# Optimization experiments

Measured on AMD Instinct MI355X. Metric: run time of the kernel, lower is better.

Reference implementation:

```python
import jax, jax.numpy as jnp
from jax import lax

D_MODEL = 1024
BATCH = 32
SEQ = 256
DEPTH = 2
DEC_BATCH = 8
DEC_SEQ = 1024
PAST_LEN = 256

GRID_W = 64
Q_BLOCK = 128
CHUNK = 128
HEAD_DIM = 64
ATTN_W = D_MODEL // 2
N_HEADS = ATTN_W // HEAD_DIM
N_KV_HEADS = N_HEADS // 4
KV_W = N_KV_HEADS * HEAD_DIM
LRU_W = D_MODEL // 4
LRU_BLOCKS = 4
LRU_BW = LRU_W // LRU_BLOCKS
CONV_W = 4
RG_C = 8.0
MLP_W = D_MODEL // 4
MLP_GROUPS = 4
MLP_GW = MLP_W // MLP_GROUPS
MIX_W = ATTN_W + LRU_W + MLP_W
IN_W = ATTN_W + 2 * KV_W + 2 * LRU_W + 2 * MLP_W
SPLITS = (ATTN_W, ATTN_W + KV_W, ATTN_W + 2 * KV_W,
          ATTN_W + 2 * KV_W + LRU_W, ATTN_W + 2 * KV_W + 2 * LRU_W)
D_FF = 4 * D_MODEL
ROPE_THETA = 10000.0
ALPHA = (2 * DEPTH) ** 0.25
BETA = (8 * DEPTH) ** -0.25
EPS = 1e-6


def _layernorm(x, g, b):
    xf = x.astype(jnp.float32)
    mu = jnp.mean(xf, -1, keepdims=True)
    var = jnp.mean(jnp.square(xf - mu), -1, keepdims=True)
    return ((xf - mu) * lax.rsqrt(var + EPS) * g + b).astype(x.dtype)


def _rmsnorm(x, g):
    xf = x.astype(jnp.float32)
    return (xf * lax.rsqrt(jnp.mean(xf * xf, -1, keepdims=True) + EPS) * g).astype(x.dtype)


def _axial_rope(x):
    L = x.shape[1]
    rows = L // GRID_W
    pos_row = jnp.repeat(jnp.arange(rows), GRID_W).astype(jnp.float32)
    pos_col = jnp.tile(jnp.arange(GRID_W), rows).astype(jnp.float32)
    n_f = HEAD_DIM // 4
    inv = ROPE_THETA ** (-jnp.arange(n_f, dtype=jnp.float32) / n_f)
    ang = jnp.concatenate([pos_row[:, None] * inv, pos_col[:, None] * inv], -1)
    cos = jnp.cos(ang)[None, :, None, :]
    sin = jnp.sin(ang)[None, :, None, :]
    x1 = x[..., 0::2].astype(jnp.float32)
    x2 = x[..., 1::2].astype(jnp.float32)
    o = jnp.stack([x1 * cos - x2 * sin, x1 * sin + x2 * cos], -1)
    return o.reshape(x.shape).astype(x.dtype)


def _block_attention(q, k, v):
    B, Lq = q.shape[:2]
    G = N_HEADS // N_KV_HEADS
    nb = Lq // Q_BLOCK
    qb = q.reshape(B, nb, Q_BLOCK, N_KV_HEADS, G, HEAD_DIM).transpose(1, 0, 2, 3, 4, 5)
    scale = HEAD_DIM ** -0.5

    def one_block(qblk):
        s = jnp.einsum('bqkgd,btkd->bkgqt', qblk, k).astype(jnp.float32) * scale
        p = jax.nn.softmax(s, axis=-1).astype(v.dtype)
        return jnp.einsum('bkgqt,btkd->bqkgd', p, v)

    o = lax.map(one_block, qb)
    return o.transpose(1, 0, 2, 3, 4, 5).reshape(B, Lq, ATTN_W)


def _dwconv(x, w, b):
    L = x.shape[1]
    left = (CONV_W - 1) // 2
    right = CONV_W - 1 - left
    xp = jnp.pad(x, ((0, 0), (left, right), (0, 0)))
    return sum(xp[:, j:j + L] * w[j] for j in range(CONV_W)) + b


def _rglru_dir(x, wa, ba, wx, bx, lam, h0):
    B, L, _ = x.shape
    xb = x.reshape(B, L, LRU_BLOCKS, LRU_BW)
    r = jax.nn.sigmoid((jnp.einsum('blnc,ncd->blnd', xb, wa).reshape(B, L, LRU_W) + ba).astype(jnp.float32))
    i = jax.nn.sigmoid((jnp.einsum('blnc,ncd->blnd', xb, wx).reshape(B, L, LRU_W) + bx).astype(jnp.float32))
    log_a = -RG_C * jax.nn.softplus(-lam.astype(jnp.float32)) * r
    a = jnp.exp(log_a)
    u = jnp.sqrt(-jnp.expm1(2.0 * log_a)) * i * x.astype(jnp.float32)

    def combine(e1, e2):
        a1, b1 = e1
        a2, b2 = e2
        return a1 * a2, a2 * b1 + b2

    A, Bc = lax.associative_scan(combine, (a, u), axis=1)
    h = A * h0.astype(jnp.float32)[:, None, :] + Bc
    return h, h[:, -1]


def _rglru_bidir(x, lp, h0):
    hf, sf = _rglru_dir(x, lp['wa'][0], lp['ba'][0], lp['wx'][0], lp['bx'][0], lp['lam'][0], h0[:, 0])
    hb, sb = _rglru_dir(jnp.flip(x, 1), lp['wa'][1], lp['ba'][1], lp['wx'][1], lp['bx'][1],
                        lp['lam'][1], h0[:, 1])
    y = (hf + jnp.flip(hb, 1)).astype(x.dtype)
    return y, jnp.stack([sf, sb], 1).astype(x.dtype)


def _chunk_gmlp(zm, lp):
    z = jax.nn.gelu(zm)
    u, v = z[..., :MLP_W], z[..., MLP_W:]
    v = _layernorm(v, lp['mlp_g'], lp['mlp_b'])
    B, L, _ = v.shape
    vb = v.reshape(B, L // CHUNK, CHUNK, MLP_GROUPS, MLP_GW)
    s = jnp.einsum('gpq,bnqgc->bnpgc', lp['ws'], vb) + lp['bs'].T[None, None, :, :, None]
    return u * s.reshape(B, L, MLP_W)


def _mixer(h, lp, ctx):
    B, L, _ = h.shape
    z = h @ lp['w_in']
    q, k, v, xr, gr, zm = jnp.split(z, SPLITS, axis=-1)
    q = _rmsnorm(q.reshape(B, L, N_HEADS, HEAD_DIM), lp['q_g'])
    k = _rmsnorm(k.reshape(B, L, N_KV_HEADS, HEAD_DIM), lp['k_g'])
    v = v.reshape(B, L, N_KV_HEADS, HEAD_DIM)
    if ctx is None:
        attn = _block_attention(q, k, v)
        h0 = jnp.zeros((B, 2, LRU_W), h.dtype)
    else:
        ck, cv, cs = ctx
        keys = jnp.concatenate([ck, _axial_rope(k)], axis=1)
        vals = jnp.concatenate([cv, v], axis=1)
        attn = _block_attention(_axial_rope(q), keys, vals)
        h0 = cs
    xc = _dwconv(xr, lp['conv_w'], lp['conv_b'])
    y_lru, s_fin = _rglru_bidir(xc, lp, h0)
    y_lru = y_lru * jax.nn.gelu(gr)
    y_mlp = _chunk_gmlp(zm, lp)
    out = jnp.concatenate([attn, y_lru, y_mlp], axis=-1) @ lp['w_out']
    return out, k, v, s_fin


def _layer(x, mod, lp, ctx):
    sh1, sc1, g1, sh2, sc2, g2 = jnp.split(mod, 6, axis=-1)
    out, k, v, s = _mixer(x * (1 + sc1) + sh1, lp, ctx)
    x = _layernorm(ALPHA * x + g1 * out, lp['ln1_g'], lp['ln1_b'])
    hff = x * (1 + sc2) + sh2
    f = jnp.square(jax.nn.relu(hff @ lp['w_ff1'] + lp['b_ff1'])) @ lp['w_ff2'] + lp['b_ff2']
    x = _layernorm(ALPHA * x + g2 * f, lp['ln2_g'], lp['ln2_b'])
    return x, k, v, s


def setup_inputs(seed: int = 0) -> dict:
    key = jax.random.key(seed)
    ks = jax.random.split(key, 40)
    nrm = lambda i, shape, s: jax.random.normal(ks[i], shape, jnp.float32) * s
    a8 = jax.random.uniform(ks[20], (DEPTH, 2, LRU_W), jnp.float32, 0.9, 0.999)
    sig = a8 ** (1.0 / RG_C)
    lam = jnp.log(sig) - jnp.log1p(-sig)
    return {
        "x_prompt": nrm(0, (BATCH, SEQ, D_MODEL), 1.0),
        "x_sample": nrm(1, (DEC_BATCH, DEC_SEQ, D_MODEL), 1.0),
        "c": nrm(2, (DEC_BATCH, D_MODEL), 1.0),
        "cache_k": nrm(3, (DEC_BATCH, DEPTH, PAST_LEN, N_KV_HEADS, HEAD_DIM), 1.0),
        "cache_v": nrm(4, (DEC_BATCH, DEPTH, PAST_LEN, N_KV_HEADS, HEAD_DIM), 1.0),
        "state_lru": nrm(5, (DEC_BATCH, DEPTH, 2, LRU_W), 0.5),
        "c_ctx": nrm(6, (D_MODEL,), 1.0),
        "w_ada": nrm(7, (DEPTH, D_MODEL, 6 * D_MODEL), 0.5 * D_MODEL ** -0.5),
        "b_ada": nrm(8, (DEPTH, 6 * D_MODEL), 0.02),
        "w_in": nrm(9, (DEPTH, D_MODEL, IN_W), D_MODEL ** -0.5),
        "q_norm_g": 1.0 + nrm(10, (DEPTH, HEAD_DIM), 0.02),
        "k_norm_g": 1.0 + nrm(11, (DEPTH, HEAD_DIM), 0.02),
        "conv_w": nrm(12, (DEPTH, CONV_W, LRU_W), CONV_W ** -0.5),
        "conv_b": nrm(13, (DEPTH, LRU_W), 0.02),
        "lru_wa": nrm(14, (DEPTH, 2, LRU_BLOCKS, LRU_BW, LRU_BW), LRU_BW ** -0.5),
        "lru_ba": nrm(15, (DEPTH, 2, LRU_W), 0.02),
        "lru_wx": nrm(16, (DEPTH, 2, LRU_BLOCKS, LRU_BW, LRU_BW), LRU_BW ** -0.5),
        "lru_bx": nrm(17, (DEPTH, 2, LRU_W), 0.02),
        "lru_lam": lam,
        "mlp_norm_g": 1.0 + nrm(18, (DEPTH, MLP_W), 0.02),
        "mlp_norm_b": nrm(19, (DEPTH, MLP_W), 0.02),
        "mlp_ws": nrm(21, (DEPTH, MLP_GROUPS, CHUNK, CHUNK), 0.5 * CHUNK ** -0.5),
        "mlp_bs": 1.0 + nrm(22, (DEPTH, MLP_GROUPS, CHUNK), 0.02),
        "w_out": nrm(23, (DEPTH, MIX_W, D_MODEL), BETA * MIX_W ** -0.5),
        "ln1_g": 1.0 + nrm(24, (DEPTH, D_MODEL), 0.02),
        "ln1_b": nrm(25, (DEPTH, D_MODEL), 0.02),
        "w_ff1": nrm(26, (DEPTH, D_MODEL, D_FF), D_MODEL ** -0.5),
        "b_ff1": nrm(27, (DEPTH, D_FF), 0.02),
        "w_ff2": nrm(28, (DEPTH, D_FF, D_MODEL), BETA * D_FF ** -0.5),
        "b_ff2": nrm(29, (DEPTH, D_MODEL), 0.02),
        "ln2_g": 1.0 + nrm(30, (DEPTH, D_MODEL), 0.02),
        "ln2_b": nrm(31, (DEPTH, D_MODEL), 0.02),
    }


def reference(x_prompt, x_sample, c, cache_k, cache_v, state_lru, c_ctx, w_ada, b_ada, w_in,
              q_norm_g, k_norm_g, conv_w, conv_b, lru_wa, lru_ba, lru_wx, lru_bx, lru_lam,
              mlp_norm_g, mlp_norm_b, mlp_ws, mlp_bs, w_out, ln1_g, ln1_b, w_ff1, b_ff1,
              w_ff2, b_ff2, ln2_g, ln2_b):
    y_prompt = x_prompt
    y_sample = x_sample
    new_k, new_v, new_s = [], [], []
    for l in range(DEPTH):
        lp = dict(w_in=w_in[l], q_g=q_norm_g[l], k_g=k_norm_g[l], conv_w=conv_w[l], conv_b=conv_b[l],
                  wa=lru_wa[l], ba=lru_ba[l], wx=lru_wx[l], bx=lru_bx[l], lam=lru_lam[l],
                  mlp_g=mlp_norm_g[l], mlp_b=mlp_norm_b[l], ws=mlp_ws[l], bs=mlp_bs[l],
                  w_out=w_out[l], ln1_g=ln1_g[l], ln1_b=ln1_b[l], w_ff1=w_ff1[l], b_ff1=b_ff1[l],
                  w_ff2=w_ff2[l], b_ff2=b_ff2[l], ln2_g=ln2_g[l], ln2_b=ln2_b[l])
        mod_ctx = (jax.nn.silu(c_ctx) @ w_ada[l] + b_ada[l])[None, None, :]
        mod_lat = (jax.nn.silu(c) @ w_ada[l] + b_ada[l])[:, None, :]
        y_prompt, k_l, v_l, s_l = _layer(y_prompt, mod_ctx, lp, None)
        new_k.append(k_l)
        new_v.append(v_l)
        new_s.append(s_l)
        y_sample, _, _, _ = _layer(y_sample, mod_lat, lp,
                                   (cache_k[:, l], cache_v[:, l], state_lru[:, l]))
    new_cache_k = jnp.stack(new_k, axis=1)
    new_cache_v = jnp.stack(new_v, axis=1)
    new_state_lru = jnp.stack(new_s, axis=1)
    return (y_prompt, y_sample, new_cache_k, new_cache_v, new_state_lru)
```

## Files before the change

### kernel.hip

```cpp
#include <hip/hip_runtime.h>
#include <hip/hip_cooperative_groups.h>
#include <cstdio>
#include <cstdint>
namespace cg = cooperative_groups;

#ifndef MULTI_LAUNCH
#define MULTI_LAUNCH 0
#endif

typedef unsigned short bf16_t;
using bf16x8 = __attribute__((ext_vector_type(8))) short;
using f32x4 = __attribute__((ext_vector_type(4))) float;
#define DEV __device__ __forceinline__
#define VTID ((int)(threadIdx.x & 255))
#define VBID ((int)(blockIdx.x * 2 + (threadIdx.x >> 8)))
#define VNB ((int)(gridDim.x * 2))

constexpr int MT = 16384;
constexpr int NPHASE = 18;
constexpr size_t OFF_YK = 16777216, OFF_YV = OFF_YK + 2097152, OFF_ST = OFF_YV + 2097152;
constexpr float ALPHA = 1.41421356237f;
constexpr float QSCALE = 0.125f * 1.4426950408889634f;
constexpr int SMEM_BYTES = 131072;

// ... 713 lines not shown
#pragma unroll
      for (int jn = 0; jn < 4; ++jn)
#pragma unroll
        for (int s = 0; s < 2; ++s) kf[jn][s] = *(const bf16x8*)(Ks + (jn * 16 + c15) * 72 + s * 32 + q * 8);
      __builtin_amdgcn_sched_barrier(0);
#pragma unroll
      for (int jn = 0; jn < 4; ++jn)
#pragma unroll
        for (int t = 0; t < 2; ++t) s4[t][jn] = mfma16(kf[jn][0], qf[t][0], f32x4{0.f, 0.f, 0.f, 0.f});
#pragma unroll
      for (int jn = 0; jn < 4; ++jn)
#pragma unroll
        for (int t = 0; t < 2; ++t) s4[t][jn] = mfma16(kf[jn][1], qf[t][1], s4[t][jn]);
      __builtin_amdgcn_sched_barrier(0);
    }
    U8 vf[4][2];
#pragma unroll
    for (int jn = 0; jn < 4; ++jn)
#pragma unroll
      for (int ks = 0; ks < 2; ++ks) vf[jn][ks].u = *(const uint4*)(Vs + (jn * 16 + c15) * 136 + ks * 32 + q * 8);
    __builtin_amdgcn_sched_barrier(0);
    U8 pb[2][2];
#pragma unroll
    for (int t = 0; t < 2; ++t) {
      float mx = s4[t][0][0];
#pragma unroll
      for (int jn = 0; jn < 4; ++jn)
#pragma unroll
        for (int r = 0; r < 4; ++r) mx = fmaxf(mx, s4[t][jn][r]);
      mx = fmaxf(mx, __shfl_xor(mx, 16)); mx = fmaxf(mx, __shfl_xor(mx, 32));
      const float mnew = fmaxf(mrow[t], mx);
      const float alpha = __builtin_amdgcn_exp2f(mrow[t] - mnew);
      mrow[t] = mnew;
      float ls = 0.f;
#pragma unroll
      for (int jn = 0; jn < 4; ++jn)
#pragma unroll
        for (int r = 0; r < 4; ++r) { const float pv = __builtin_amdgcn_exp2f(s4[t][jn][r] - mnew); s4[t][jn][r] = pv; ls += pv; }
      lrow[t] = lrow[t] * alpha + ls;
#pragma unroll
      for (int jn = 0; jn < 4; ++jn) { o[t][jn][0] *= alpha; o[t][jn][1] *= alpha; o[t][jn][2] *= alpha; o[t][jn][3] *= alpha; }
#pragma unroll
      for (int ks = 0; ks < 2; ++ks) {
        pb[t][ks].w[0] = pack2(s4[t][2 * ks][0], s4[t][2 * ks][1]); pb[t][ks].w[1] = pack2(s4[t][2 * ks][2], s4[t][2 * ks][3]);
        pb[t][ks].w[2] = pack2(s4[t][2 * ks + 1][0], s4[t][2 * ks + 1][1]); pb[t][ks].w[3] = pack2(s4[t][2 * ks + 1][2], s4[t][2 * ks + 1][3]);
      }
    }
#pragma unroll
    for (int ks = 0; ks < 2; ++ks)
#pragma unroll
      for (int jn = 0; jn < 4; ++jn)
#pragma unroll
        for (int t = 0; t < 2; ++t) o[t][jn] = mfma16(vf[jn][ks].v, pb[t][ks].v, o[t][jn]);
    if (kt + 1 < nkt) {
      ATT_STORE(cur ^ 1);
      if (kt + 2 < nkt) ATT_LOAD(kt + 2);
    }
    __syncthreads();
  }
#undef ATT_LOAD
#undef ATT_STORE
  float* mrg = (float*)(sm + 73728) + (size_t)(qg * 64 + lane) * 37;
  float lt[2];
#pragma unroll
  for (int t = 0; t < 2; ++t) { float a = lrow[t]; a += __shfl_xor(a, 16); a += __shfl_xor(a, 32); lt[t] = a; }
  if (kh == 1) {
#pragma unroll
    for (int t = 0; t < 2; ++t) {
      mrg[t * 18 + 0] = mrow[t]; mrg[t * 18 + 1] = lt[t];
#pragma unroll
      for (int jn = 0; jn < 4; ++jn)
#pragma unroll
        for (int r = 0; r < 4; ++r) mrg[t * 18 + 2 + jn * 4 + r] = o[t][jn][r];
    }
  }
  __syncthreads();
  if (kh == 0) {
#pragma unroll
    for (int t = 0; t < 2; ++t) {
      const float m1 = mrg[t * 18 + 0], l1 = mrg[t * 18 + 1];
      const float mm = fmaxf(mrow[t], m1);
      const float a0 = __builtin_amdgcn_exp2f(mrow[t] - mm), a1 = __builtin_amdgcn_exp2f(m1 - mm);
      const float inv = 1.f / (a0 * lt[t] + a1 * l1);
      const float c0 = a0 * inv, c1 = a1 * inv;
      bf16_t* orow = p.abuf + (size_t)(mq + t * 16 + c15) * 1024 + h * 64 + q * 4;
#pragma unroll
      for (int jn = 0; jn < 4; ++jn) {
        const float x0 = c0 * o[t][jn][0] + c1 * mrg[t * 18 + 2 + jn * 4 + 0], x1 = c0 * o[t][jn][1] + c1 * mrg[t * 18 + 2 + jn * 4 + 1];
        const float x2 = c0 * o[t][jn][2] + c1 * mrg[t * 18 + 2 + jn * 4 + 2], x3 = c0 * o[t][jn][3] + c1 * mrg[t * 18 + 2 + jn * 4 + 3];
        uint2 ov; ov.x = pack2(x0, x1); ov.y = pack2(x2, x3);
        *(uint2*)(orow + jn * 16) = ov;
      }
    }
  }
  __syncthreads();
}

DEV void gmlp_item(const Params& p, int l, int it, char* smem) {
  const int tid = VTID, lane = tid & 63, w = tid >> 6, q = lane >> 4, c15 = lane & 15;
  const int chunk = it >> 2, g = it & 3, m0 = chunk * 128;
  bf16_t* vt = (bf16_t*)smem;
  const float* wsg = p.mlp_ws + (size_t)(l * 4 + g) * 16384;
  float4 wa[2][4][2];
#pragma unroll
  for (int nt = 0; nt < 2; ++nt)
#pragma unroll
    for (int s = 0; s < 4; ++s) {
      const float* ap = wsg + ((2 * w + nt) * 16 + c15) * 128 + s * 32 + q * 8;
      wa[nt][s][0] = *(const float4*)ap; wa[nt][s][1] = *(const float4*)(ap + 4);
    }
  uint4 vin[4];
#pragma unroll
  for (int i = 0; i < 4; ++i) { const int id = tid + 256 * i; vin[i] = *(const uint4*)(p.zf + (size_t)(m0 + (id >> 3)) * 1792 + 1536 + g * 64 + (id & 7) * 8); }
#pragma unroll
  for (int i = 0; i < 4; ++i) {
    const int id = tid + 256 * i, qq = id >> 3, cc = id & 7;
    U8 v; v.u = vin[i];
#pragma unroll
    for (int j = 0; j < 8; ++j) vt[(cc * 8 + j) * 136 + qq] = v.h[j];
  }
  __syncthreads();
  f32x4 acc[4][2];
#pragma unroll
  for (int mt = 0; mt < 4; ++mt)
#pragma unroll
    for (int nt = 0; nt < 2; ++nt) acc[mt][nt] = f32x4{0.f, 0.f, 0.f, 0.f};
#pragma unroll
  for (int s = 0; s < 4; ++s) {
    bf16x8 af[4];
#pragma unroll
    for (int mt = 0; mt < 4; ++mt) af[mt] = *(const bf16x8*)(vt + (mt * 16 + c15) * 136 + s * 32 + q * 8);
#pragma unroll
    for (int nt = 0; nt < 2; ++nt) {
      U8 bb;
      bb.w[0] = pack2(wa[nt][s][0].x, wa[nt][s][0].y); bb.w[1] = pack2(wa[nt][s][0].z, wa[nt][s][0].w);
      bb.w[2] = pack2(wa[nt][s][1].x, wa[nt][s][1].y); bb.w[3] = pack2(wa[nt][s][1].z, wa[nt][s][1].w);
#pragma unroll
      for (int mt = 0; mt < 4; ++mt) acc[mt][nt] = mfma16(af[mt], bb.v, acc[mt][nt]);
    }
  }
#pragma unroll
  for (int nt = 0; nt < 2; ++nt) {
    const int pp = (2 * w + nt) * 16 + c15;
    const size_t m = m0 + pp;
    const float bsv = p.mlp_bs[(l * 4 + g) * 128 + pp];
#pragma unroll
    for (int mt = 0; mt < 4; ++mt) {
      const int c = mt * 16 + q * 4;
      const uint2 uu = *(const uint2*)(p.zf + m * 1792 + 1280 + g * 64 + c);
      const float u0 = gelu_t(__uint_as_float(uu.x << 16)), u1 = gelu_t(__uint_as_float(uu.x & 0xffff0000u)), u2 = gelu_t(__uint_as_float(uu.y << 16)), u3 = gelu_t(__uint_as_float(uu.y & 0xffff0000u));
      uint2 o; o.x = pack2(u0 * (acc[mt][nt][0] + bsv), u1 * (acc[mt][nt][1] + bsv)); o.y = pack2(u2 * (acc[mt][nt][2] + bsv), u3 * (acc[mt][nt][3] + bsv));
      *(uint2*)(p.abuf + m * 1024 + 768 + g * 64 + c) = o;
    }
  }
  __syncthreads();
}

DEV void lru_apply_item(const Params& p, int l, int ti2) {
  const int C = VTID;
  const int ti = ti2 >> 1, th = (ti2 & 1) * 32;
  const int m0 = ti * 64;
  int ms, L, b; bool lat = m0 >= 8192;
  if (!lat) { ms = m0 & ~255; L = 256; b = m0 >> 8; } else { ms = 8192 + ((m0 - 8192) & ~1023); L = 1024; b = (m0 - 8192) >> 10; }
  const int k = (m0 - ms) >> 6, nt = L >> 6;
  const float* PCf = p.au; const float* HLf = p.au + (size_t)MT * 256;
  const float* PCb = p.au + (size_t)2 * MT * 256; const float* HLb = p.au + (size_t)3 * MT * 256;
  float cf = lat ? p.state_lru[((size_t)(b * 2 + l) * 2 + 0) * 256 + C] : 0.f;
  float cb = lat ? p.state_lru[((size_t)(b * 2 + l) * 2 + 1) * 256 + C] : 0.f;
  {
    float pc[15], hl[15];
#pragma unroll
    for (int i = 0; i < 15; ++i) {
      const bool act = i < k;
      const size_t e = (size_t)(ms + 64 * i + 63) * 256 + C;
      pc[i] = act ? PCf[e] : 1.f; hl[i] = act ? HLf[e] : 0.f;
    }
#pragma unroll
    for (int i = 0; i < 15; ++i) cf = pc[i] * cf + hl[i];
  }
  {
    float pc[15], hl[15];
#pragma unroll
    for (int i = 0; i < 15; ++i) {
      const int tix = nt - 1 - i;
      const bool act = tix > k;
      const size_t e = (size_t)(ms + 64 * tix) * 256 + C;
      pc[i] = act ? PCb[e] : 1.f; hl[i] = act ? HLb[e] : 0.f;
    }
#pragma unroll
    for (int i = 0; i < 15; ++i) cb = pc[i] * cb + hl[i];
  }
  float hf_last = 0.f, hb_first = 0.f;
#pragma unroll 16
  for (int t = th; t < th + 32; ++t) {
    const size_t m = m0 + t;
    const float hf = PCf[m * 256 + C] * cf + HLf[m * 256 + C];
    const float hb = PCb[m * 256 + C] * cb + HLb[m * 256 + C];
    const float g = gelu_t(bf2f(p.zf[m * 1792 + 1024 + C]));
    p.abuf[m * 1024 + 512 + C] = f2bf((hf + hb) * g);
    if (t == 0) hb_first = hb;
    if (t == 63) hf_last = hf;
  }
  if (!lat) {
    if (k == nt - 1 && th == 32) p.out[OFF_ST + ((size_t)(b * 2 + l) * 2 + 0) * 256 + C] = hf_last;
    if (k == 0 && th == 0) p.out[OFF_ST + ((size_t)(b * 2 + l) * 2 + 1) * 256 + C] = hb_first;
  }
}

DEV void mixer_phase(const Params& p, int l, char* smem_raw, char* smem) {
  {
    const int x = blockIdx.x & 7, j = blockIdx.x >> 3;
#pragma unroll 1
    for (int k = 0; k < 4; ++k) attn_item(p, l, ((k >> 1) << 9) + 64 * x + j + 32 * (k & 1), smem_raw);
  }
  {
    const int x = blockIdx.x & 7, lh = (blockIdx.x >> 3) * 2 + (threadIdx.x >> 8);
    lru_apply_item(p, l, (own_row(x, (lh >> 1) * 64) >> 6) * 2 + (lh & 1));
    gmlp_item(p, l, (own_row(x, (lh >> 2) * 128) >> 7) * 4 + (lh & 3), smem);
  }
}

DEV void prep_phase_full(const Params& p, int l, char* smem) {
  {
    const int xcd = blockIdx.x & 7, lh = (blockIdx.x >> 3) * 2 + (threadIdx.x >> 8);
#pragma unroll 1
    for (int k = 0; k < 2; ++k) { const int li = lh + 64 * k; lru_gate_item(p, l, (own_row(xcd, (li >> 2) * 64) >> 6) * 4 + (li & 3), smem); }
  }
  const int lane = threadIdx.x & 63, mstride = gridDim.x * 8;
  int vm = blockIdx.x * 8 + (threadIdx.x >> 6);
  const int coff = lane < 32 ? 512 + lane * 8 : 1536 + (lane - 32) * 8;
  uint4 n1 = *(const uint4*)(p.zf + (size_t)xrow(vm) * 1792 + coff);
  uint4 n2 = *(const uint4*)(p.zf + (size_t)xrow((vm + mstride < MT) ? vm + mstride : vm) * 1792 + coff);
  for (; vm < MT; vm += mstride) {
    const uint4 c = n1; n1 = n2;
    const int mn = xrow((vm + 2 * mstride < MT) ? vm + 2 * mstride : vm);
    n2 = *(const uint4*)(p.zf + (size_t)mn * 1792 + coff);
    prep_token_row(p, l, xrow(vm), lane, c);
  }
}


#define XB_TMO      128
#define XB_XCNT(j)  (256  + 64 * (j))
#define XB_XSUB(j)  (1280 + 64 * (j))
#define XB_XGEN(j)  (2304 + 64 * (j))
#define XB_TOP      3328
#define XB_TOPGEN   3392
#define XCD_BAR_WORDS 3456
#define XB_SPIN_CAP (1u << 18)
#define LAS __attribute__((address_space(3)))
DEV unsigned xb_ld(unsigned* p) { return __hip_atomic_load(p, __ATOMIC_RELAXED, __HIP_MEMORY_SCOPE_AGENT); }
DEV unsigned xb_add(unsigned* p, unsigned v) { return __hip_atomic_fetch_add(p, v, __ATOMIC_RELAXED, __HIP_MEMORY_SCOPE_AGENT); }
DEV unsigned xb_xcc_id() { return (unsigned)__builtin_amdgcn_s_getreg((3 << 11) | 20) & 0xFu; }
#define XB_SPIN(cond, bar) do { unsigned _sp = 0; while (cond) { __builtin_amdgcn_s_sleep(1); \
    if ((++_sp & 255u) == 0u) { if (xb_ld(&(bar)[XB_TMO])) break; if (_sp > XB_SPIN_CAP) { atomicAdd(&(bar)[XB_TMO], 1u); break; } } } } while (0)
struct XcdBarrier { unsigned* bar; unsigned x; volatile LAS unsigned* st; };
DEV XcdBarrier xcd_barrier_post(unsigned* bar, volatile LAS unsigned* st) {
  XcdBarrier b; b.bar = bar; b.x = xb_xcc_id(); b.st = st;
  if (threadIdx.x == 0) (void)xb_add(&bar[XB_XCNT(b.x)], 1u);
  return b;
}
DEV void xcd_barrier_complete(unsigned* bar, unsigned x, unsigned& nloc, unsigned& nx) {
  const unsigned G = gridDim.x * gridDim.y * gridDim.z;
  unsigned sum, cnt, mine, sp = 0u;
  for (;;) {
    sum = 0u; cnt = 0u; mine = 0u;
#pragma unroll
    for (unsigned j = 0; j < 16; ++j) { const unsigned c = xb_ld(&bar[XB_XCNT(j)]); sum += c; cnt += (c > 0u) ? 1u : 0u; mine = (j == x) ? c : mine; }
    if (sum == G) break;
    __builtin_amdgcn_s_sleep(1);
    if ((++sp & 255u) == 0u) { if (xb_ld(&bar[XB_TMO])) break; if (sp > XB_SPIN_CAP) { atomicAdd(&bar[XB_TMO], 1u); break; } }
  }
  nloc = mine > 0u ? mine : 1u; nx = cnt > 0u ? cnt : 1u;
}
DEV void xcd_barrier(const XcdBarrier& b) {
  asm volatile("s_waitcnt vmcnt(0)" ::: "memory");
  __syncthreads();
  if (threadIdx.x == 0) {
    unsigned* bar = b.bar;
    __builtin_amdgcn_s_waitcnt(0);
    unsigned nloc = b.st[0], nx = b.st[1];
    if (nloc == 0u) { xcd_barrier_complete(bar, b.x, nloc, nx); b.st[0] = nloc; b.st[1] = nx; }
    const unsigned old = xb_add(&bar[XB_XSUB(b.x)], 1u);
    const unsigned gen = old / nloc;
    if (old + 1u == (gen + 1u) * nloc) {
      __builtin_amdgcn_fence(__ATOMIC_RELEASE, "agent");
      asm volatile("s_waitcnt vmcnt(0)" ::: "memory");
      const unsigned og = xb_add(&bar[XB_TOP], 1u);
      const unsigned tg = og / nx;
      if (og + 1u == (tg + 1u) * nx) xb_add(&bar[XB_TOPGEN], 1u);
      else XB_SPIN(xb_ld(&bar[XB_TOPGEN]) == tg, bar);
      __builtin_amdgcn_fence(__ATOMIC_ACQUIRE, "agent");
      xb_add(&bar[XB_XGEN(b.x)], 1u);
      asm volatile("s_waitcnt vmcnt(0)" ::: "memory");
    } else {
      XB_SPIN(xb_ld(&bar[XB_XGEN(b.x)]) == gen, bar);
      __builtin_amdgcn_fence(__ATOMIC_ACQUIRE, "agent");
      asm volatile("s_waitcnt vmcnt(0)" ::: "memory");
    }
  }
  __syncthreads();
}

#define PH(i, call) if (ph_lo <= (i) && (i) < ph_hi) { if ((i) > ph_lo) xcd_barrier(xb); call; }
#define LAYER(l, b) \
  PH(b + 0, ln_mod_phase(p, l, l == 0 ? 0 : 1)) \
  PH(b + 1, gemm_phase<1>(p, l, p.abuf, p.wt_in + (size_t)l * 1792 * 1024, 1792, 1024, (LAS3 unsigned char*)smem_raw)) \
  PH(b + 2, prep_phase_full(p, l, smem)) \
  PH(b + 3, mixer_phase(p, l, smem_raw, smem)) \
  PH(b + 4, gemm_phase<2>(p, l, p.abuf, p.wt_out + (size_t)l * 1024 * 1024, 1024, 1024, (LAS3 unsigned char*)smem_raw)) \
  PH(b + 5, ln_mod_phase(p, l, 2)) \
  PH(b + 6, gemm_phase<3>(p, l, p.abuf, p.wt_ff1 + (size_t)l * 4096 * 1024, 4096, 1024, (LAS3 unsigned char*)smem_raw)) \
  PH(b + 7, gemm_phase<4>(p, l, p.zf, p.wt_ff2 + (size_t)l * 1024 * 4096, 1024, 4096, (LAS3 unsigned char*)smem_raw))

__global__ void __launch_bounds__(512, 2) mega_kernel(Params p, int ph_lo, int ph_hi) {
  extern __shared__ __attribute__((aligned(16))) char smem_raw[];
  char* smem = smem_raw + (threadIdx.x >> 8) * 65536;
  __shared__ uint4 xb_words;
  if (threadIdx.x == 0) xb_words = make_uint4(0u, 0u, 0u, 0u);
  __syncthreads();
  XcdBarrier xb = xcd_barrier_post(p.bar, (volatile LAS unsigned*)&xb_words);
  if (ph_hi > 1000) { cg::grid_group grid = cg::this_grid(); grid.sync(); }
  PH(0, phase0(p, smem))
  LAYER(0, 1)
  LAYER(1, 9)
  PH(17, ln_mod_phase(p, 1, 3))
}

extern "C" void kernel_launch(void* const* d_in, const int* in_sizes, int n_in, void* d_out, int out_size, void* d_ws, size_t ws_size,
                              hipStream_t stream) {
  static int grid_blocks = 0;
  if (!grid_blocks) {
    int dev = 0, cus = 0, per_cu = 0;
    hipGetDevice(&dev);
    hipDeviceGetAttribute(&cus, hipDeviceAttributeMultiprocessorCount, dev);
    hipFuncSetAttribute((const void*)mega_kernel, hipFuncAttributeMaxDynamicSharedMemorySize, SMEM_BYTES);
    hipOccupancyMaxActiveBlocksPerMultiprocessor(&per_cu, (const void*)mega_kernel, 512, SMEM_BYTES);
    if (per_cu < 1) per_cu = 1;
    if (per_cu > 1) per_cu = 1;
    grid_blocks = cus * per_cu;
  }
  Params p{};
  const float** pin = (const float**)&p;
  for (int i = 0; i < 32; ++i) pin[i] = (const float*)d_in[i];
  p.out = (float*)d_out;
  char* ws = (char*)d_ws;
  size_t off = 0;
  p.bar = (unsigned*)(ws + off); off += 16384;
  p.rstat = (float*)(ws + off); off += (size_t)MT * 2 * 4;
  p.kb_lat = (bf16_t*)(ws + off); off += (size_t)2 * 8 * 2 * 1280 * 64 * 2;
  p.vt_lat = (bf16_t*)(ws + off); off += (size_t)2 * 8 * 2 * 1280 * 64 * 2;
  p.kb_ctx = (bf16_t*)(ws + off); off += (size_t)32 * 2 * 256 * 64 * 2;
  p.vt_ctx = (bf16_t*)(ws + off); off += (size_t)32 * 2 * 256 * 64 * 2;
  p.wt_in = (bf16_t*)(ws + off); off += (size_t)2 * 1792 * 1024 * 2;
  p.wt_out = (bf16_t*)(ws + off); off += (size_t)2 * 1024 * 1024 * 2;
  p.wt_ff1 = (bf16_t*)(ws + off); off += (size_t)2 * 4096 * 1024 * 2;
  p.wt_ff2 = (bf16_t*)(ws + off); off += (size_t)2 * 4096 * 1024 * 2;
  p.wt_lru = (bf16_t*)(ws + off); off += (size_t)64 * 4096 * 2;
  p.mod = (float*)(ws + off); off += (size_t)2 * 9 * 6144 * 4;
  p.rope = (float*)(ws + off); off += (size_t)2048 * 4;
  p.cdec = (float*)(ws + off); off += (size_t)1024 * 4;
  p.abuf = (bf16_t*)(ws + off); off += (size_t)MT * 1024 * 2;
  p.zf = (bf16_t*)(ws + off);
  p.au = (float*)(ws + off + (size_t)MT * 1792 * 2);
  off += (size_t)MT * 4096 * 2;
  if (off > ws_size) { fprintf(stderr, "workspace too small: need %zu have %zu\n", off, ws_size); return; }
  (void)hipMemsetAsync(p.bar, 0, XCD_BAR_WORDS * 4, stream);
#if MULTI_LAUNCH
  for (int ph = 0; ph < NPHASE; ++ph) {
    hipLaunchKernelGGL(mega_kernel, dim3(grid_blocks), dim3(512), SMEM_BYTES, stream, p, ph, ph + 1);
  }
#else
  int lo = 0, hi = NPHASE;
  void* args[] = {&p, &lo, &hi};
  hipError_t e = hipLaunchCooperativeKernel((void*)mega_kernel, dim3(grid_blocks), dim3(512), args, SMEM_BYTES, stream);
  if (e != hipSuccess) fprintf(stderr, "cooperative launch failed: %s (grid %d)\n", hipGetErrorString(e), grid_blocks);
#endif
}
```

Baseline: 1.334 ms.

## Use XCD-local barriers between phases when block-to-XCD mapping is verified

Each block records which XCD it runs on in a bitmask. Before the first layer the kernel checks that each blockIdx&7 class maps to exactly one XCD and that the grid is 256 blocks. If so, later phase boundaries use a barrier that only synchronises blocks within the same XCD instead of the two-level global barrier. This assumes the work partition in each phase only needs data produced by the same XCD, and correctness depends on that assumption holding for every phase.

```diff
diff --git a/kernel.hip b/kernel.hip
--- a/kernel.hip
+++ b/kernel.hip
@@ -1039,9 +1039,26 @@
   __syncthreads();
 }
 
-#define PH(i, call) if (ph_lo <= (i) && (i) < ph_hi) { if ((i) > ph_lo) xcd_barrier(xb); call; }
-#define LAYER(l, b) \
-  PH(b + 0, ln_mod_phase(p, l, l == 0 ? 0 : 1)) \
+#define XB_MISMATCH 160
+DEV void xcd_barrier_local(const XcdBarrier& b) {
+  asm volatile("s_waitcnt vmcnt(0)" ::: "memory");
+  __syncthreads();
+  if (threadIdx.x == 0) {
+    unsigned* bar = b.bar;
+    __builtin_amdgcn_s_waitcnt(0);
+    const unsigned nloc = b.st[0];
+    const unsigned old = xb_add(&bar[XB_XSUB(b.x)], 1u);
+    const unsigned gen = old / nloc;
+    if (old + 1u == (gen + 1u) * nloc) xb_add(&bar[XB_XGEN(b.x)], 1u);
+    else XB_SPIN(xb_ld(&bar[XB_XGEN(b.x)]) == gen, bar);
+    __builtin_amdgcn_fence(__ATOMIC_ACQUIRE, "agent");
+    asm volatile("s_waitcnt vmcnt(0)" ::: "memory");
+  }
+  __syncthreads();
+}
+
+#define PH(i, call) if (ph_lo <= (i) && (i) < ph_hi) { if ((i) > ph_lo) { if ((i) >= 2 && xcd_local) xcd_barrier_local(xb); else xcd_barrier(xb); } call; }
+#define LAYER_REST(l, b) \
   PH(b + 1, gemm_phase<1>(p, l, p.abuf, p.wt_in + (size_t)l * 1792 * 1024, 1792, 1024, (LAS3 unsigned char*)smem_raw)) \
   PH(b + 2, prep_phase_full(p, l, smem)) \
   PH(b + 3, mixer_phase(p, l, smem_raw, smem)) \
@@ -1057,10 +1074,18 @@
   if (threadIdx.x == 0) xb_words = make_uint4(0u, 0u, 0u, 0u);
   __syncthreads();
   XcdBarrier xb = xcd_barrier_post(p.bar, (volatile LAS unsigned*)&xb_words);
+  if (threadIdx.x == 0) atomicOr(&p.bar[XB_MISMATCH + (blockIdx.x & 7u)], 1u << xb.x);
   if (ph_hi > 1000) { cg::grid_group grid = cg::this_grid(); grid.sync(); }
+  bool xcd_local = false;
   PH(0, phase0(p, smem))
-  LAYER(0, 1)
-  LAYER(1, 9)
+  PH(1, { unsigned all = 0u; bool one = true;
+          for (int c = 0; c < 8; ++c) { const unsigned m = xb_ld(&p.bar[XB_MISMATCH + c]); one = one && (__builtin_popcount(m) == 1); all |= m; }
+          xcd_local = one && all == 0xFFu && gridDim.x == 256; }
+        ln_mod_phase(p, 0, 0))
+#undef LAYER0_P1
+  LAYER_REST(0, 1)
+  PH(9, ln_mod_phase(p, 1, 1))
+  LAYER_REST(1, 9)
   PH(17, ln_mod_phase(p, 1, 3))
 }
 
```

Result: faster. 1.279 ms (-4.1%).
